# Optimization experiments

Hardware: AMD Instinct MI355X
Metric: run time of the kernel (lower is better)

Reference implementation:

```python
import jax, jax.numpy as jnp
from jax import lax
import numpy as np

D_MODEL = 1024
BATCH = 2
SEQ = 16384
DEPTH = 2
DEC_BATCH = 4
DEC_SEQ = 4096

GRID_W = 64
N_MEM = 256
EPS = 1e-6
CONV_W = 1024
CONV_K = 3
NA_HEADS = 16
NA_HEAD_DIM = 64
NA_W = NA_HEADS * NA_HEAD_DIM
NA_WIN_ROWS = 8
NA_WIN_COLS = 16
LRU_W = 1024
LRU_BLOCKS = 8
LRU_BW = LRU_W // LRU_BLOCKS
LRU_CONV_K = 4
LRU_C = 8.0
SGU_W = 1024
SGU_GROUPS = 8
SGU_GD = SGU_W // SGU_GROUPS
SGU_CHUNK = 128
MEM_HEADS = 4
MEM_HEAD_DIM = 128
MEM_W = MEM_HEADS * MEM_HEAD_DIM
N_EVEN = (DEPTH + 1) // 2
N_ODD = DEPTH // 2
EVEN_SIZES = (CONV_W, CONV_W, CONV_W, CONV_W, NA_W, NA_W, NA_W, NA_W, MEM_W, MEM_W)
ODD_SIZES = (LRU_W, LRU_W, SGU_W, SGU_W, SGU_W, MEM_W, MEM_W)
EVEN_IN = sum(EVEN_SIZES)
ODD_IN = sum(ODD_SIZES)
EVEN_OUT = CONV_W + NA_W + MEM_W
ODD_OUT = LRU_W + SGU_W + MEM_W


def rmsnorm(x, g):
    xf = x.astype(jnp.float32)
    y = xf * lax.rsqrt(jnp.mean(xf * xf, axis=-1, keepdims=True) + EPS)
    return (y * g.astype(jnp.float32)).astype(x.dtype)


def split_cols(z, sizes):
    idx = [int(s) for s in np.cumsum(sizes)[:-1]]
    return jnp.split(z, idx, axis=-1)


def depthwise_conv(x, w, b, pad_left):
    K = w.shape[0]
    T = x.shape[1]
    xp = jnp.pad(x, ((0, 0), (pad_left, K - 1 - pad_left), (0, 0)))
    y = b
    for j in range(K):
        y = y + w[j] * xp[:, j:j + T]
    return y


def neighbourhood_attention(q, k, v, rpb):
    Bsz, T, H, Dh = q.shape
    rows = T // GRID_W
    wr = min(NA_WIN_ROWS, rows)
    qg = q.reshape(Bsz, rows, GRID_W, H, Dh) * (Dh ** -0.5)
    kg = k.reshape(Bsz, rows, GRID_W, H, Dh)
    vg = v.reshape(Bsz, rows, GRID_W, H, Dh)
    col = jnp.arange(GRID_W)
    cstart = jnp.clip(col - NA_WIN_COLS // 2, 0, GRID_W - NA_WIN_COLS)
    col_ok = (col[None, :] >= cstart[:, None]) & (col[None, :] < cstart[:, None] + NA_WIN_COLS)
    dc_idx = jnp.clip(col[None, :] - col[:, None], -(NA_WIN_COLS - 1), NA_WIN_COLS - 1) + NA_WIN_COLS - 1
    rpb32 = rpb.astype(jnp.float32)

    def row_block(r):
        rstart = jnp.clip(r - wr // 2, 0, rows - wr)
        k_blk = lax.dynamic_slice_in_dim(kg, rstart, wr, axis=1)
        v_blk = lax.dynamic_slice_in_dim(vg, rstart, wr, axis=1)
        q_r = lax.dynamic_index_in_dim(qg, r, axis=1, keepdims=False)
        s = jnp.einsum('bchd,bwkhd->bhcwk', q_r, k_blk).astype(jnp.float32)
        dr_idx = rstart + jnp.arange(wr) - r + NA_WIN_ROWS - 1
        bias = rpb32[:, dr_idx[None, :, None], dc_idx[:, None, :]]
        s = jnp.where(col_ok[None, None, :, None, :], s + bias[None], -jnp.inf)
        p = jax.nn.softmax(s, axis=(-2, -1)).astype(v.dtype)
        return jnp.einsum('bhcwk,bwkhd->bchd', p, v_blk)

    out = lax.map(row_block, jnp.arange(rows))
    return jnp.moveaxis(out, 0, 1).reshape(Bsz, T, H * Dh)


def memory_attention(q, mem_k, mem_v):
    Bsz, T = q.shape[:2]
    s = jnp.einsum('bthd,bmhd->bhtm', q, mem_k).astype(jnp.float32) * (MEM_HEAD_DIM ** -0.5)
    p = jax.nn.softmax(s, axis=-1).astype(q.dtype)
    return jnp.einsum('bhtm,bmhd->bthd', p, mem_v).reshape(Bsz, T, MEM_W)


def lru_combine(c1, c2):
    a1, b1 = c1
    a2, b2 = c2
    return a1 * a2, a2 * b1 + b2


def rglru_direction(xc, wa, ba, wi, bi, lam, reverse):
    Bsz, T, _ = xc.shape
    xb = xc.reshape(Bsz, T, LRU_BLOCKS, LRU_BW)
    r = jax.nn.sigmoid(jnp.einsum('btni,nij->btnj', xb, wa.astype(jnp.float32)).reshape(Bsz, T, LRU_W) + ba.astype(jnp.float32))
    i = jax.nn.sigmoid(jnp.einsum('btni,nij->btnj', xb, wi.astype(jnp.float32)).reshape(Bsz, T, LRU_W) + bi.astype(jnp.float32))
    log_a = -LRU_C * r * jax.nn.softplus(-lam.astype(jnp.float32))
    a = jnp.exp(log_a)
    b = jnp.sqrt(-jnp.expm1(2.0 * log_a)) * (i * xc)
    _, h = lax.associative_scan(lru_combine, (a, b), axis=1, reverse=reverse)
    return h


def spatial_gating(u, v, g, ws, bs):
    Bsz, T, _ = v.shape
    vn = rmsnorm(v, g).reshape(Bsz, T // SGU_CHUNK, SGU_CHUNK, SGU_GROUPS, SGU_GD)
    mixed = jnp.einsum('gpq,bnqgd->bnpgd', ws, vn) + bs.T[None, None, :, :, None]
    return u * mixed.reshape(Bsz, T, SGU_W)


def even_mixer(h, mem_k, mem_v, w_in, conv_w, conv_b, rpb, w_out):
    Bsz, T, _ = h.shape
    bg, cg, xv, ga, q, k, v, gb, qm, gm = split_cols(h @ w_in, EVEN_SIZES)
    ya = bg * depthwise_conv(cg * xv, conv_w, conv_b, CONV_K // 2) * jax.nn.silu(ga)
    hs = (Bsz, T, NA_HEADS, NA_HEAD_DIM)
    yb = neighbourhood_attention(q.reshape(hs), k.reshape(hs), v.reshape(hs), rpb) * jax.nn.silu(gb)
    ym = memory_attention(qm.reshape(Bsz, T, MEM_HEADS, MEM_HEAD_DIM), mem_k, mem_v) * jax.nn.silu(gm)
    return jnp.concatenate([ya, yb, ym], axis=-1) @ w_out


def odd_mixer(h, mem_k, mem_v, w_in, conv_w, conv_b, lru_wa, lru_ba, lru_wi, lru_bi, lru_lam,
              sgu_g, sgu_w, sgu_b, w_out):
    Bsz, T, _ = h.shape
    xr, gc, u, v, gd, qm, gm = split_cols(h @ w_in, ODD_SIZES)
    xc = depthwise_conv(xr, conv_w, conv_b, LRU_CONV_K // 2).astype(jnp.float32)
    hc = (rglru_direction(xc, lru_wa[0], lru_ba[0], lru_wi[0], lru_bi[0], lru_lam[0], False)
          + rglru_direction(xc, lru_wa[1], lru_ba[1], lru_wi[1], lru_bi[1], lru_lam[1], True))
    yc = hc.astype(h.dtype) * jax.nn.silu(gc)
    yd = spatial_gating(u, v, sgu_g, sgu_w, sgu_b) * jax.nn.silu(gd)
    ym = memory_attention(qm.reshape(Bsz, T, MEM_HEADS, MEM_HEAD_DIM), mem_k, mem_v) * jax.nn.silu(gm)
    return jnp.concatenate([yc, yd, ym], axis=-1) @ w_out


def trunk(x, mem, norm_g, mem_norm_g, w_mem_kv, ev_w_in, ev_conv_w, ev_conv_b, ev_rpb, ev_w_out,
          od_w_in, od_conv_w, od_conv_b, od_lru_wa, od_lru_ba, od_lru_wi, od_lru_bi, od_lru_lam,
          od_sgu_g, od_sgu_w, od_sgu_b, od_w_out, final_g):
    Bsz, n_mem, _ = mem.shape
    for layer in range(DEPTH):
        mk, mv = split_cols(rmsnorm(mem, mem_norm_g[layer]) @ w_mem_kv[layer], (MEM_W, MEM_W))
        mk = mk.reshape(Bsz, n_mem, MEM_HEADS, MEM_HEAD_DIM)
        mv = mv.reshape(Bsz, n_mem, MEM_HEADS, MEM_HEAD_DIM)
        h = rmsnorm(x, norm_g[layer])
        if layer % 2 == 0:
            e = layer // 2
            x = x + even_mixer(h, mk, mv, ev_w_in[e], ev_conv_w[e], ev_conv_b[e], ev_rpb[e], ev_w_out[e])
        else:
            o = layer // 2
            x = x + odd_mixer(h, mk, mv, od_w_in[o], od_conv_w[o], od_conv_b[o], od_lru_wa[o], od_lru_ba[o],
                              od_lru_wi[o], od_lru_bi[o], od_lru_lam[o], od_sgu_g[o], od_sgu_w[o], od_sgu_b[o],
                              od_w_out[o])
    return rmsnorm(x, final_g)


def setup_inputs(seed: int = 0) -> dict:
    key = jax.random.key(seed)
    ks = jax.random.split(key, 32)
    f32 = jnp.float32

    def nrm(k, shape, scale):
        return jax.random.normal(k, shape, f32) * scale

    a0 = jax.random.uniform(ks[20], (N_ODD, 2, LRU_W), f32, minval=0.9, maxval=0.999)
    return {
        "x_prompt": nrm(ks[0], (BATCH, SEQ, D_MODEL), 1.0),
        "x_sample": nrm(ks[1], (DEC_BATCH, DEC_SEQ, D_MODEL), 1.0),
        "mem_prompt": nrm(ks[2], (BATCH, N_MEM, D_MODEL), 1.0),
        "mem_sample": nrm(ks[3], (DEC_BATCH, N_MEM, D_MODEL), 1.0),
        "norm_g": 1.0 + nrm(ks[4], (DEPTH, D_MODEL), 0.01),
        "mem_norm_g": 1.0 + nrm(ks[5], (DEPTH, D_MODEL), 0.01),
        "w_mem_kv": nrm(ks[6], (DEPTH, D_MODEL, 2 * MEM_W), D_MODEL ** -0.5),
        "ev_w_in": nrm(ks[7], (N_EVEN, D_MODEL, EVEN_IN), D_MODEL ** -0.5),
        "ev_conv_w": nrm(ks[8], (N_EVEN, CONV_K, CONV_W), CONV_K ** -0.5),
        "ev_conv_b": nrm(ks[9], (N_EVEN, CONV_W), 0.01),
        "ev_rpb": nrm(ks[10], (N_EVEN, NA_HEADS, 2 * NA_WIN_ROWS - 1, 2 * NA_WIN_COLS - 1), 0.1),
        "ev_w_out": nrm(ks[11], (N_EVEN, EVEN_OUT, D_MODEL), EVEN_OUT ** -0.5),
        "od_w_in": nrm(ks[12], (N_ODD, D_MODEL, ODD_IN), D_MODEL ** -0.5),
        "od_conv_w": nrm(ks[13], (N_ODD, LRU_CONV_K, LRU_W), LRU_CONV_K ** -0.5),
        "od_conv_b": nrm(ks[14], (N_ODD, LRU_W), 0.01),
        "od_lru_wa": nrm(ks[15], (N_ODD, 2, LRU_BLOCKS, LRU_BW, LRU_BW), LRU_BW ** -0.5),
        "od_lru_ba": nrm(ks[16], (N_ODD, 2, LRU_W), 0.1),
        "od_lru_wi": nrm(ks[17], (N_ODD, 2, LRU_BLOCKS, LRU_BW, LRU_BW), LRU_BW ** -0.5),
        "od_lru_bi": nrm(ks[18], (N_ODD, 2, LRU_W), 0.1),
        "od_lru_lam": jnp.log(a0) - jnp.log1p(-a0),
        "od_sgu_g": 1.0 + nrm(ks[21], (N_ODD, SGU_W), 0.01),
        "od_sgu_w": nrm(ks[22], (N_ODD, SGU_GROUPS, SGU_CHUNK, SGU_CHUNK), SGU_CHUNK ** -0.5),
        "od_sgu_b": 1.0 + nrm(ks[23], (N_ODD, SGU_GROUPS, SGU_CHUNK), 0.01),
        "od_w_out": nrm(ks[24], (N_ODD, ODD_OUT, D_MODEL), ODD_OUT ** -0.5),
        "final_g": 1.0 + nrm(ks[25], (D_MODEL,), 0.01),
    }


def reference(x_prompt, x_sample, mem_prompt, mem_sample, norm_g, mem_norm_g, w_mem_kv, ev_w_in, ev_conv_w,
              ev_conv_b, ev_rpb, ev_w_out, od_w_in, od_conv_w, od_conv_b, od_lru_wa, od_lru_ba, od_lru_wi,
              od_lru_bi, od_lru_lam, od_sgu_g, od_sgu_w, od_sgu_b, od_w_out, final_g):
    y_prompt = trunk(x_prompt, mem_prompt, norm_g, mem_norm_g, w_mem_kv, ev_w_in, ev_conv_w, ev_conv_b, ev_rpb,
                     ev_w_out, od_w_in, od_conv_w, od_conv_b, od_lru_wa, od_lru_ba, od_lru_wi, od_lru_bi,
                     od_lru_lam, od_sgu_g, od_sgu_w, od_sgu_b, od_w_out, final_g)
    y_sample = trunk(x_sample, mem_sample, norm_g, mem_norm_g, w_mem_kv, ev_w_in, ev_conv_w, ev_conv_b, ev_rpb,
                     ev_w_out, od_w_in, od_conv_w, od_conv_b, od_lru_wa, od_lru_ba, od_lru_wi, od_lru_bi,
                     od_lru_lam, od_sgu_g, od_sgu_w, od_sgu_b, od_w_out, final_g)
    return (y_prompt, y_sample)
```

## Files before the change

### kernel.hip

```cpp
#include <hip/hip_runtime.h>
#include <hip/hip_cooperative_groups.h>
#include <cstdio>
namespace cg = cooperative_groups;
namespace pg8 {
#define PG8_LAS __attribute__((address_space(3)))
typedef unsigned short bf16_t;
typedef short bf16x8 __attribute__((ext_vector_type(8)));
typedef float f32x4 __attribute__((ext_vector_type(4)));
typedef unsigned u32x4 __attribute__((ext_vector_type(4)));
constexpr int BM = 256, BK = 64, HALF = 128, HTB = HALF * BK * 2  , STAGE_BYTES = 8 * HTB, NXCD = 8, WGM = 8;

__host__ __device__ __forceinline__ int lds_byte(int r, int c) { const int st = (r >> 4) * 2 + (c >> 5), rr = r & 15, cc = c & 31, ob = rr * 64 + cc * 2; return st * 1024 + (ob ^ (((ob >> 9) & 1) << 5)); }
__host__ __device__ __forceinline__ void stage_rc(int b, int& R, int& C) { const int st = b / 1024, sb = b % 1024, swz = sb ^ (((sb >> 9) & 1) << 5); R = (st >> 1) * 16 + swz / 64; C = (st & 1) * 32 + (swz % 64) / 2; }
__host__ __device__ __forceinline__ int perm32(int rho) { const int n = rho >> 4, i = rho & 15; return 8 * (i >> 2) + 4 * n + (i & 3); }

struct Unit { int pm, pn; };
struct Gemm { const bf16_t* A; const bf16_t* Bt; int M, N, K; };

struct StaticOrder {
    int nM, nN, nwg, G, c;
    __host__ __device__ void init(int M, int N, int G_, int c_) { nM = M / BM; nN = N / BM; nwg = nM * nN; G = G_; c = c_; }
    __host__ __device__ bool next(int i, Unit& u) const {
        const long L = (long)i * G + c; if (L >= nwg) return false;
        int wgid = (int)L; { const int q = nwg / NXCD, r = nwg % NXCD, xcd = wgid % NXCD, off = wgid / NXCD; wgid = (xcd < r ? xcd * (q + 1) : r * (q + 1) + (xcd - r) * q) + off; }
// ... 297 lines not shown
__device__ __forceinline__ void rms_row_bf16(const float* xrow, const float* g, bf16_t* orow, int lane) {
    const f32x4* xr = (const f32x4*)xrow + lane; f32x4 v[4]; float s = 0.f;
#pragma unroll
    for (int j = 0; j < 4; ++j) { v[j] = xr[64 * j]; s += (v[j].x * v[j].x + v[j].y * v[j].y) + (v[j].z * v[j].z + v[j].w * v[j].w); }
    const float rstd = __builtin_amdgcn_rsqf(wave_sum(s) * (1.0f / 1024.0f) + EPS);
    const f32x4* gr = (const f32x4*)g + lane; u32x2_t* o8 = (u32x2_t*)orow + lane;
#pragma unroll
    for (int j = 0; j < 4; ++j) { const f32x4 gg = gr[64 * j]; u32x2_t o; o.x = pk2(v[j].x * rstd * gg.x, v[j].y * rstd * gg.y); o.y = pk2(v[j].z * rstd * gg.z, v[j].w * rstd * gg.w); o8[64 * j] = o; }
}
__device__ __forceinline__ void rms_row_f32(float* xrow, const float* g, int lane) {
    f32x4* xr = (f32x4*)xrow + lane; f32x4 v[4]; float s = 0.f;
#pragma unroll
    for (int j = 0; j < 4; ++j) { v[j] = xr[64 * j]; s += (v[j].x * v[j].x + v[j].y * v[j].y) + (v[j].z * v[j].z + v[j].w * v[j].w); }
    const float rstd = __builtin_amdgcn_rsqf(wave_sum(s) * (1.0f / 1024.0f) + EPS);
    const f32x4* gr = (const f32x4*)g + lane;
#pragma unroll
    for (int j = 0; j < 4; ++j) { const f32x4 gg = gr[64 * j]; f32x4 o; o.x = v[j].x * rstd * gg.x; o.y = v[j].y * rstd * gg.y; o.z = v[j].z * rstd * gg.z; o.w = v[j].w * rstd * gg.w; xr[64 * j] = o; }
}

__device__ __forceinline__ void conv_even_item(const bf16_t* z, const float* cw, const float* cb, bf16_t* y, int t, int T, int lane) {
    const int s = t & (T - 1);
#pragma unroll
    for (int half = 0; half < 2; ++half) {
        const int c0 = half * 512 + lane * 8;
        const bf16_t* zr = z + (size_t)t * LDZ + c0;
        const u32x4_t bg = *(const u32x4_t*)(zr), ga = *(const u32x4_t*)(zr + 3072);
        const u32x4_t cg1 = *(const u32x4_t*)(zr + 1024), xv1 = *(const u32x4_t*)(zr + 2048);
        u32x4_t cg0 = {0, 0, 0, 0}, xv0 = {0, 0, 0, 0}, cg2 = {0, 0, 0, 0}, xv2 = {0, 0, 0, 0};
        if (s > 0) { cg0 = *(const u32x4_t*)(zr - LDZ + 1024); xv0 = *(const u32x4_t*)(zr - LDZ + 2048); }
        if (s < T - 1) { cg2 = *(const u32x4_t*)(zr + LDZ + 1024); xv2 = *(const u32x4_t*)(zr + LDZ + 2048); }
        float w0[8], w1[8], w2[8], bb[8];
#pragma unroll
        for (int e = 0; e < 8; e += 4) {
            const f32x4 a = *(const f32x4*)(cw + c0 + e), b = *(const f32x4*)(cw + 1024 + c0 + e), c = *(const f32x4*)(cw + 2048 + c0 + e), d = *(const f32x4*)(cb + c0 + e);
#pragma unroll
            for (int k = 0; k < 4; ++k) { w0[e + k] = a[k]; w1[e + k] = b[k]; w2[e + k] = c[k]; bb[e + k] = d[k]; }
        }
        float o[8];
#pragma unroll
        for (int k = 0; k < 4; ++k) {
            const float p0l = bflo(cg0[k]) * bflo(xv0[k]), p0h = bfhi(cg0[k]) * bfhi(xv0[k]);
            const float p1l = bflo(cg1[k]) * bflo(xv1[k]), p1h = bfhi(cg1[k]) * bfhi(xv1[k]);
            const float p2l = bflo(cg2[k]) * bflo(xv2[k]), p2h = bfhi(cg2[k]) * bfhi(xv2[k]);
            const float cl = bb[2 * k] + w0[2 * k] * p0l + w1[2 * k] * p1l + w2[2 * k] * p2l;
            const float ch = bb[2 * k + 1] + w0[2 * k + 1] * p0h + w1[2 * k + 1] * p1h + w2[2 * k + 1] * p2h;
            o[2 * k] = bflo(bg[k]) * cl * silu(bflo(ga[k]));
            o[2 * k + 1] = bfhi(bg[k]) * ch * silu(bfhi(ga[k]));
        }
        u32x4_t w; w.x = pk2(o[0], o[1]); w.y = pk2(o[2], o[3]); w.z = pk2(o[4], o[5]); w.w = pk2(o[6], o[7]);
        *(u32x4_t*)(y + (size_t)t * LDY + c0) = w;
    }
}

__device__ __forceinline__ void conv_odd_item(const bf16_t* z, const float* cw, const float* cb, bf16_t* xc, int t, int T, int lane) {
    const int s = t & (T - 1);
#pragma unroll
    for (int half = 0; half < 2; ++half) {
        const int c0 = half * 512 + lane * 8;
        const bf16_t* zr = z + (size_t)t * LDZ + c0;
        float acc[8];
#pragma unroll
        for (int e = 0; e < 8; e += 4) { const f32x4 d = *(const f32x4*)(cb + c0 + e); acc[e] = d[0]; acc[e + 1] = d[1]; acc[e + 2] = d[2]; acc[e + 3] = d[3]; }
#pragma unroll
        for (int j = 0; j < 4; ++j) {
            const int sj = s + j - 2;
            if (sj >= 0 && sj < T) {
                const u32x4_t xv = *(const u32x4_t*)(zr + (ptrdiff_t)(j - 2) * LDZ);
                const f32x4 wa = *(const f32x4*)(cw + j * 1024 + c0), wb = *(const f32x4*)(cw + j * 1024 + c0 + 4);
                acc[0] += wa[0] * bflo(xv[0]); acc[1] += wa[1] * bfhi(xv[0]); acc[2] += wa[2] * bflo(xv[1]); acc[3] += wa[3] * bfhi(xv[1]);
                acc[4] += wb[0] * bflo(xv[2]); acc[5] += wb[1] * bfhi(xv[2]); acc[6] += wb[2] * bflo(xv[3]); acc[7] += wb[3] * bfhi(xv[3]);
            }
        }
        u32x4_t w; w.x = pk2(acc[0], acc[1]); w.y = pk2(acc[2], acc[3]); w.z = pk2(acc[4], acc[5]); w.w = pk2(acc[6], acc[7]);
        *(u32x4_t*)(xc + (size_t)t * 1024 + c0) = w;
    }
}
__device__ __forceinline__ void rstd_item(const float* part, float* rstd, int tg, int lane) {
    const float* p = part + tg * 64 + lane; float s = 0.f;
#pragma unroll
    for (int i = 0; i < 8; ++i) s += p[(size_t)i * SEG];
    rstd[tg * 64 + lane] = __builtin_amdgcn_rsqf(s * (1.0f / 1024.0f) + EPS);
}

__device__ __forceinline__ void na_item(const bf16_t* z, const bf16_t* vT, bf16_t* y, const float* rpb, int item, int T, int lane) {
    const int g = item & 3, h = (item >> 2) & 15, R = item >> 6;
    const int rows = T >> 6, seq = R / rows, r = R - seq * rows, seq_base = seq * T;
    int rstart = r - 4; rstart = rstart < 0 ? 0 : rstart; rstart = rstart > rows - 8 ? rows - 8 : rstart;
    const int wb = (g == 0) ? 0 : (g == 1) ? 8 : (g == 2) ? 24 : 32;
    const int fr = lane & 15, fq = lane >> 4;
    const bf16_t* qp = z + (size_t)(seq_base + r * 64 + g * 16 + fr) * LDZ + 4096 + h * 64 + fq * 8;
    const bf16x8 q0 = ld8(qp), q1 = ld8(qp + 32);
    const int kcolA = wb + (fr >> 2) * 8 + (fr & 3);
    const int qc = g * 16 + fr;
    int cstart = qc - 8; cstart = cstart < 0 ? 0 : cstart; cstart = cstart > 48 ? 48 : cstart;
    float s[8][8];
    float mx = -1e30f;
#pragma unroll
    for (int kr = 0; kr < 8; ++kr) {
        const bf16_t* kp = z + (size_t)(seq_base + (rstart + kr) * 64 + kcolA) * LDZ + 5120 + h * 64 + fq * 8;
        const bf16x8 k00 = ld8(kp), k01 = ld8(kp + 32), k10 = ld8(kp + 4 * LDZ), k11 = ld8(kp + 4 * LDZ + 32);
        f32x4 a0 = {0.f, 0.f, 0.f, 0.f}, a1 = {0.f, 0.f, 0.f, 0.f};
        a0 = mfma16(k00, q0, a0); a0 = mfma16(k01, q1, a0);
        a1 = mfma16(k10, q0, a1); a1 = mfma16(k11, q1, a1);
        const int dr = rstart + kr - r + 7;
        const float* bp = rpb + (h * 15 + dr) * 31 + 15;
#pragma unroll
        for (int e = 0; e < 8; ++e) {
            const int kc = wb + fq * 8 + e;
            const bool ok = (kc >= cstart) && (kc < cstart + 16);
            int dc = kc - qc; dc = dc < -15 ? -15 : dc; dc = dc > 15 ? 15 : dc;
            const float sc = (e < 4 ? a0[e & 3] : a1[e & 3]) * 0.125f + bp[dc];
            s[kr][e] = ok ? sc : -1e30f;
            mx = fmaxf(mx, s[kr][e]);
        }
    }
    mx = fmaxf(mx, __shfl_xor(mx, 16)); mx = fmaxf(mx, __shfl_xor(mx, 32));
    float sum = 0.f;
#pragma unroll
    for (int kr = 0; kr < 8; ++kr)
#pragma unroll
        for (int e = 0; e < 8; ++e) { const float p = __expf(s[kr][e] - mx); s[kr][e] = p; sum += p; }
    sum += __shfl_xor(sum, 16); sum += __shfl_xor(sum, 32);
    f32x4 o[4];
#pragma unroll
    for (int dt = 0; dt < 4; ++dt) o[dt] = (f32x4){0.f, 0.f, 0.f, 0.f};
#pragma unroll
    for (int kr = 0; kr < 8; ++kr) {
        const bf16x8 pf = pack8(s[kr]);
        const bf16_t* vp = vT + (size_t)(h * 64 + fr) * SEG + seq_base + (rstart + kr) * 64 + wb + fq * 8;
#pragma unroll
        for (int dt = 0; dt < 4; ++dt) o[dt] = mfma16(ld8(vp + (size_t)dt * 16 * SEG), pf, o[dt]);
    }
    const float inv = frcp(sum);
    const int tok = seq_base + r * 64 + g * 16 + fr;
#pragma unroll
    for (int dt = 0; dt < 4; ++dt) {
        const int d4 = dt * 16 + fq * 4;
        const u32x2_t gr = *(const u32x2_t*)(z + (size_t)tok * LDZ + 6144 + h * 64 + d4);
        u32x2_t ow;
        ow.x = pk2(o[dt][0] * inv * silu(bflo(gr.x)), o[dt][1] * inv * silu(bfhi(gr.x)));
        ow.y = pk2(o[dt][2] * inv * silu(bflo(gr.y)), o[dt][3] * inv * silu(bfhi(gr.y)));
        *(u32x2_t*)(y + (size_t)tok * LDY + 1024 + h * 64 + d4) = ow;
    }
}

__device__ __forceinline__ void mem_item(const bf16_t* z, int qcol, int gcol, const bf16_t* mk, const bf16_t* mvT, bf16_t* y, int item, int seg, int lane) {
    const int h = item & 3, tg = item >> 2, tok0 = tg * 16;
    const int mb = seg < 2 ? seg : 2 + (tok0 >> 12);
    const int fr = lane & 15, fq = lane >> 4;
    const bf16_t* qp = z + (size_t)(tok0 + fr) * LDZ + qcol + h * 128 + fq * 8;
    bf16x8 q[4];
#pragma unroll
    for (int ks = 0; ks < 4; ++ks) q[ks] = ld8(qp + ks * 32);
    const int mrowA = (fr >> 2) * 8 + (fr & 3);
    float s[8][8];
    float mx = -1e30f;
#pragma unroll
    for (int kb = 0; kb < 8; ++kb) {
        const bf16_t* kp = mk + (size_t)(mb * 256 + kb * 32 + mrowA) * 512 + h * 128 + fq * 8;
        f32x4 a0 = {0.f, 0.f, 0.f, 0.f}, a1 = {0.f, 0.f, 0.f, 0.f};
#pragma unroll
        for (int ks = 0; ks < 4; ++ks) { a0 = mfma16(ld8(kp + ks * 32), q[ks], a0); a1 = mfma16(ld8(kp + 4 * 512 + ks * 32), q[ks], a1); }
#pragma unroll
        for (int e = 0; e < 8; ++e) { s[kb][e] = (e < 4 ? a0[e & 3] : a1[e & 3]) * 0.08838834764831845f; mx = fmaxf(mx, s[kb][e]); }
    }
    mx = fmaxf(mx, __shfl_xor(mx, 16)); mx = fmaxf(mx, __shfl_xor(mx, 32));
    float sum = 0.f;
#pragma unroll
    for (int kb = 0; kb < 8; ++kb)
#pragma unroll
        for (int e = 0; e < 8; ++e) { const float p = __expf(s[kb][e] - mx); s[kb][e] = p; sum += p; }
    sum += __shfl_xor(sum, 16); sum += __shfl_xor(sum, 32);
    f32x4 o[8];
#pragma unroll
    for (int dt = 0; dt < 8; ++dt) o[dt] = (f32x4){0.f, 0.f, 0.f, 0.f};
#pragma unroll
    for (int kb = 0; kb < 8; ++kb) {
        const bf16x8 pf = pack8(s[kb]);
        const bf16_t* vp = mvT + (size_t)(h * 128 + fr) * 1536 + mb * 256 + kb * 32 + fq * 8;
#pragma unroll
        for (int dt = 0; dt < 8; ++dt) o[dt] = mfma16(ld8(vp + (size_t)dt * 16 * 1536), pf, o[dt]);
    }
    const float inv = frcp(sum);
    const int tok = tok0 + fr;
#pragma unroll
    for (int dt = 0; dt < 8; ++dt) {
        const int d4 = dt * 16 + fq * 4;
        const u32x2_t gr = *(const u32x2_t*)(z + (size_t)tok * LDZ + gcol + h * 128 + d4);
        u32x2_t ow;
        ow.x = pk2(o[dt][0] * inv * silu(bflo(gr.x)), o[dt][1] * inv * silu(bfhi(gr.x)));
        ow.y = pk2(o[dt][2] * inv * silu(bflo(gr.y)), o[dt][3] * inv * silu(bfhi(gr.y)));
        *(u32x2_t*)(y + (size_t)tok * LDY + 2048 + h * 128 + d4) = ow;
    }
}

template <int CTRL> __device__ __forceinline__ float dppf(float oldv, float src) {
    return __int_as_float(__builtin_amdgcn_update_dpp(__float_as_int(oldv), __float_as_int(src), CTRL, 0xf, 0xf, false));
}
template <int DIR> __device__ __forceinline__ void scan16(float& A, float& B) {
    constexpr int BASE = DIR == 0 ? 0x110 : 0x100;
    { const float ap = dppf<BASE + 1>(1.f, A), bp = dppf<BASE + 1>(0.f, B); B = A * bp + B; A = A * ap; }
    { const float ap = dppf<BASE + 2>(1.f, A), bp = dppf<BASE + 2>(0.f, B); B = A * bp + B; A = A * ap; }
    { const float ap = dppf<BASE + 4>(1.f, A), bp = dppf<BASE + 4>(0.f, B); B = A * bp + B; A = A * ap; }
    { const float ap = dppf<BASE + 8>(1.f, A), bp = dppf<BASE + 8>(0.f, B); B = A * bp + B; A = A * ap; }
}
struct LruW { bf16x8 Wa[4], Wi[4]; float ba[4], bi[4], c8[4]; };
template <int DIR, bool FINAL> __device__ __forceinline__ void lru_tile(const bf16_t* xc, const LruW& W, int tok, int blk, int ch4, int lane, float (&hin)[4], float (&arun)[4], float (&hout)[4]) {
    const int fq = lane >> 4;
    const bf16_t* xp = xc + (size_t)tok * 1024 + blk * 128 + fq * 8;
    f32x4 accR = {0.f, 0.f, 0.f, 0.f}, accI = {0.f, 0.f, 0.f, 0.f};
#pragma unroll
    for (int ks = 0; ks < 4; ++ks) { const bf16x8 X = ld8(xp + ks * 32); accR = mfma16(W.Wa[ks], X, accR); accI = mfma16(W.Wi[ks], X, accI); }
    const u32x2_t xr = *(const u32x2_t*)(xc + (size_t)tok * 1024 + ch4);
    const float xv[4] = {bflo(xr.x), bfhi(xr.x), bflo(xr.y), bfhi(xr.y)};
    const int src = (lane & 48) + (DIR == 0 ? 15 : 0);
#pragma unroll
    for (int jj = 0; jj < 4; ++jj) {
        const float rg = sigm(accR[jj] + W.ba[jj]), ig = sigm(accI[jj] + W.bi[jj]);
        const float la = W.c8[jj] * rg;
        float A = __expf(la);
        float B = __builtin_amdgcn_sqrtf(fmaxf(1.0f - A * A, 0.f)) * (ig * xv[jj]);
        scan16<DIR>(A, B);
        const float hval = A * hin[jj] + B;
        hout[jj] = hval;
        hin[jj] = __shfl(hval, src);
        if (!FINAL) arun[jj] *= __shfl(A, src);
    }
}
template <bool FINAL> __device__ __forceinline__ void lru_item(const bf16_t* xc, const bf16_t* z, const bf16_t* lruw, const float* ba_, const float* bi_, const float* lam_,
                                                               float* agg, const float* carry, bf16_t* y, int item, int lane) {
    const int cgi = item & 63, chunk = item >> 6, blk = cgi >> 3, w = cgi & 7;
    const int fr = lane & 15, fq = lane >> 4;
    const int ch4 = blk * 128 + w * 16 + fq * 4;
    float hf[8][4];
#pragma unroll
    for (int dir = 0; dir < 2; ++dir) {
        LruW W;
        const bf16_t* wa = lruw + ((size_t)((0 * 2 + dir) * 8 + blk) * 128 + w * 16 + fr) * 128 + fq * 8;
        const bf16_t* wi = lruw + ((size_t)((1 * 2 + dir) * 8 + blk) * 128 + w * 16 + fr) * 128 + fq * 8;
#pragma unroll
        for (int ks = 0; ks < 4; ++ks) { W.Wa[ks] = ld8(wa + ks * 32); W.Wi[ks] = ld8(wi + ks * 32); }
        float hin[4], arun[4];
#pragma unroll
        for (int jj = 0; jj < 4; ++jj) {
            W.ba[jj] = ba_[dir * 1024 + ch4 + jj]; W.bi[jj] = bi_[dir * 1024 + ch4 + jj];
            const float lam = lam_[dir * 1024 + ch4 + jj];
            W.c8[jj] = -8.0f * log1pf(__expf(-lam));
            hin[jj] = FINAL ? carry[(size_t)(dir * 128 + chunk) * 1024 + ch4 + jj] : 0.f;
            arun[jj] = 1.f;
        }
#pragma unroll
        for (int step = 0; step < 8; ++step) {
            const int tt = dir == 0 ? step : 7 - step;
            const int tok = chunk * 128 + tt * 16 + fr;
            float hv[4];
            if (dir == 0) lru_tile<0, FINAL>(xc, W, tok, blk, ch4, lane, hin, arun, hv);
            else lru_tile<1, FINAL>(xc, W, tok, blk, ch4, lane, hin, arun, hv);
            if (FINAL) {
                if (dir == 0) {
#pragma unroll
                    for (int jj = 0; jj < 4; ++jj) hf[tt][jj] = hv[jj];
                } else {
                    const u32x2_t gr = *(const u32x2_t*)(z + (size_t)tok * LDZ + 1024 + ch4);
                    const float gc[4] = {bflo(gr.x), bfhi(gr.x), bflo(gr.y), bfhi(gr.y)};
                    float o[4];
#pragma unroll
                    for (int jj = 0; jj < 4; ++jj) o[jj] = (hf[tt][jj] + hv[jj]) * silu(gc[jj]);
                    u32x2_t ow; ow.x = pk2(o[0], o[1]); ow.y = pk2(o[2], o[3]);
                    *(u32x2_t*)(y + (size_t)tok * LDY + ch4) = ow;
                }
            }
        }
        if (!FINAL && fr == 0) {
#pragma unroll
            for (int jj = 0; jj < 4; ++jj) { float2 v; v.x = arun[jj]; v.y = hin[jj]; *(float2*)(agg + ((size_t)(dir * 128 + chunk) * 1024 + ch4 + jj) * 2) = v; }
// ... 57 lines not shown
    cg::grid_group grid = cg::this_grid();
    PG8_LAS unsigned char* lds = (PG8_LAS unsigned char*)shm;
    const int G = gridDim.x, NW = G * 8;
#define FRESH_TID() int tid = threadIdx.x; asm volatile("" : "+v"(tid)); const int lane = tid & 63, wid = tid >> 6, gw = blockIdx.x * 8 + wid; (void)lane; (void)gw
    unsigned char* ws = P.ws;
    bf16_t* WIN_E = (bf16_t*)(ws + WS_WIN_E); bf16_t* WIN_O = (bf16_t*)(ws + WS_WIN_O);
    bf16_t* WOUT_E = (bf16_t*)(ws + WS_WOUT_E); bf16_t* WOUT_O = (bf16_t*)(ws + WS_WOUT_O);
    bf16_t* WKV = (bf16_t*)(ws + WS_WKV); bf16_t* LRUW = (bf16_t*)(ws + WS_LRUW); bf16_t* SGUW = (bf16_t*)(ws + WS_SGUW);
    bf16_t* MEMN = (bf16_t*)(ws + WS_MEMN); bf16_t* MK = (bf16_t*)(ws + WS_MK); bf16_t* MVT = (bf16_t*)(ws + WS_MVT);
    bf16_t* H = (bf16_t*)(ws + WS_H); bf16_t* Z = (bf16_t*)(ws + WS_Z); bf16_t* VT = (bf16_t*)(ws + WS_VT); bf16_t* Y = (bf16_t*)(ws + WS_Y);
    float* AGG = (float*)(ws + WS_AGG); float* CARRY = (float*)(ws + WS_CARRY); float* RSTD = (float*)(ws + WS_RSTD); float* PART = (float*)(ws + WS_PART);

    unsigned* BAR = (unsigned*)(ws + WS_BAR);
    volatile LAS unsigned* xst = (volatile LAS unsigned*)(lds + 131072);
    {
        FRESH_TID();
        if (tid < 2) xst[tid] = 0u;
        if (blockIdx.x == 0) for (int i = tid; i < XCD_BAR_WORDS; i += 512) BAR[i] = 0u;
        float* scr = (float*)shm;
        constexpr int I0 = 16 * 144, I1 = 16 * 96, I2 = 40 * 16, I3 = 40 * 16, I4 = 256, I5 = 256, I6 = 64, I7 = 64;
        constexpr int NIT = I0 + I1 + I2 + I3 + I4 + I5 + I6 + I7;
        for (int it = blockIdx.x; it < NIT; it += G) {
            int r = it;
            if (r < I0) { transpose_tile(P.in[7], 1024, 9216, WIN_E, r, scr); continue; } r -= I0;
            if (r < I1) { transpose_tile(P.in[12], 1024, 6144, WIN_O, r, scr); continue; } r -= I1;
            if (r < I2) { transpose_tile(P.in[11], 2560, 1024, WOUT_E, r, scr); continue; } r -= I2;
            if (r < I3) { transpose_tile(P.in[23], 2560, 1024, WOUT_O, r, scr); continue; } r -= I3;
            if (r < I4) { transpose_tile(P.in[6], 1024, 1024, WKV, r, scr); continue; } r -= I4;
            if (r < I5) { transpose_tile(P.in[6] + (size_t)1024 * 1024, 1024, 1024, WKV + (size_t)1024 * 1024, r, scr); continue; } r -= I5;
            if (r < I6) { const int m = r >> 2; transpose_tile(P.in[15] + (size_t)m * 16384, 128, 128, LRUW + (size_t)m * 16384, r & 3, scr); continue; } r -= I6;
            { const int m = r >> 2; transpose_tile(P.in[17] + (size_t)m * 16384, 128, 128, LRUW + (size_t)(16 + m) * 16384, r & 3, scr); }
        }
        for (int i = blockIdx.x * 512 + tid; i < 8 * 128 * 128; i += G * 512) SGUW[i] = f2bf(P.in[21][i]);
        for (int it = gw; it < 2 * 1536; it += NW) {
            const int l = it / 1536, row = it - l * 1536;
            const float* src = row < 512 ? P.in[2] + (size_t)row * 1024 : P.in[3] + (size_t)(row - 512) * 1024;
            rms_row_bf16(src, P.in[5] + l * 1024, MEMN + ((size_t)l * 1536 + row) * 1024, lane);
        }
    }

    grid.sync();
    const XcdBarrier xb = xcd_barrier_post(BAR, xst);
    for (int seg = 0; seg < 3; ++seg) {
        const float* xin = seg < 2 ? P.in[0] + (size_t)seg * SEG * 1024 : P.in[1];
        float* xout = P.out + (size_t)seg * SEG * 1024;
        const int T = seg < 2 ? 16384 : 4096, nseq = seg < 2 ? 1 : 4;

        { FRESH_TID();
        for (int it = gw; it < SEG; it += NW) rms_row_bf16(xin + (size_t)it * 1024, P.in[4], H + (size_t)it * 1024, lane); }
        xcd_barrier(xb);

        {
            pg8::Gemm g; g.A = H; g.Bt = WIN_E; g.M = SEG; g.N = 8192; g.K = 1024;
            pg8::SkipOrder S; S.init(SEG, 8192, G, blockIdx.x); S.skip_from = 24; S.skip_n = 4;
            pg8::EpiZ E; E.O = Z; E.ldc = LDZ; E.skip_from = 24; E.skip_n = 4; E.colsq = nullptr; E.colsq_ld = 0;
            pg8::gemm_phase(lds, g, S, E);
        }
        {
            pg8::Gemm g; g.A = WIN_E + (size_t)6144 * 1024; g.Bt = H; g.M = 1024; g.N = SEG; g.K = 1024;
            pg8::SkipOrder S; S.init(1024, SEG, G, blockIdx.x); S.skip_from = 1 << 20; S.skip_n = 0;
            pg8::EpiZ E; E.O = VT; E.ldc = SEG; E.skip_from = 1 << 20; E.skip_n = 0; E.colsq = nullptr; E.colsq_ld = 0;
            pg8::gemm_phase(lds, g, S, E);
        }
        if (seg == 0) {
#pragma unroll 1
            for (int l = 0; l < 2; ++l) {
                {
                    pg8::Gemm g; g.A = MEMN + (size_t)l * 1536 * 1024; g.Bt = WKV + (size_t)l * 1024 * 1024; g.M = 1536; g.N = 512; g.K = 1024;
                    pg8::SkipOrder S; S.init(1536, 512, G, (blockIdx.x + G - (32 * l) % G) % G); S.skip_from = 1 << 20; S.skip_n = 0;
                    pg8::EpiZ E; E.O = MK + (size_t)l * 1536 * 512; E.ldc = 512; E.skip_from = 1 << 20; E.skip_n = 0; E.colsq = nullptr; E.colsq_ld = 0;
                    pg8::gemm_phase(lds, g, S, E);
                }
                {
                    pg8::Gemm g; g.A = WKV + (size_t)l * 1024 * 1024 + (size_t)512 * 1024; g.Bt = MEMN + (size_t)l * 1536 * 1024; g.M = 512; g.N = 1536; g.K = 1024;
                    pg8::SkipOrder S; S.init(512, 1536, G, (blockIdx.x + G - (32 * l + 16) % G) % G); S.skip_from = 1 << 20; S.skip_n = 0;
                    pg8::EpiZ E; E.O = MVT + (size_t)l * 512 * 1536; E.ldc = 1536; E.skip_from = 1 << 20; E.skip_n = 0; E.colsq = nullptr; E.colsq_ld = 0;
                    pg8::gemm_phase(lds, g, S, E);
                }
            }
        }
        xcd_barrier(xb);

        { FRESH_TID();
        for (int it = gw; it < 16384 + 4096 + 16384; it += NW) {
            if (it < 16384) na_item(Z, VT, Y, P.in[10], it, T, lane);
            else if (it < 16384 + 4096) mem_item(Z, 7168, 7680, MK, MVT, Y, it - 16384, seg, lane);
            else conv_even_item(Z, P.in[8], P.in[9], Y, it - 20480, T, lane);
        } }
        xcd_barrier(xb);

        {
            pg8::Gemm g; g.A = Y; g.Bt = WOUT_E; g.M = SEG; g.N = 1024; g.K = 2560;
            pg8::StaticOrder S; S.init(SEG, 1024, G, blockIdx.x);
            pg8::EpiRes E; E.xin = xin; E.out = xout;
            pg8::gemm_phase(lds, g, S, E);
        }
        xcd_barrier(xb);

        { FRESH_TID();
        for (int it = gw; it < SEG; it += NW) rms_row_bf16(xout + (size_t)it * 1024, P.in[4] + 1024, H + (size_t)it * 1024, lane); }
        xcd_barrier(xb);

        {
            pg8::Gemm g; g.A = H; g.Bt = WIN_O; g.M = SEG; g.N = 5120; g.K = 1024;
            pg8::SkipOrder S; S.init(SEG, 5120, G, blockIdx.x); S.skip_from = 12; S.skip_n = 4;
            pg8::EpiZ E; E.O = Z; E.ldc = LDZ; E.skip_from = 12; E.skip_n = 4; E.colsq = nullptr; E.colsq_ld = 0;
            pg8::gemm_phase(lds, g, S, E);
        }
        {
            pg8::Gemm g; g.A = WIN_O + (size_t)3072 * 1024; g.Bt = H; g.M = 1024; g.N = SEG; g.K = 1024;
            pg8::SkipOrder S; S.init(1024, SEG, G, blockIdx.x); S.skip_from = 1 << 20; S.skip_n = 0;
            pg8::EpiZ E; E.O = VT; E.ldc = SEG; E.skip_from = 1 << 20; E.skip_n = 0; E.colsq = PART; E.colsq_ld = SEG;
            pg8::gemm_phase(lds, g, S, E);
        }
        xcd_barrier(xb);

        { FRESH_TID();
        for (int it = gw; it < SEG + 256; it += NW) {
            if (it < SEG) conv_odd_item(Z, P.in[13], P.in[14], H, it, T, lane);
            else rstd_item(PART, RSTD, it - SEG, lane);
        } }
        xcd_barrier(xb);

        { FRESH_TID();
        for (int it = gw; it < 8192 + 8192 + 4096; it += NW) {
            if (it < 8192) lru_item<false>(H, Z, LRUW, P.in[16], P.in[18], P.in[19], AGG, CARRY, Y, it, lane);
            else if (it < 16384) sgu_item(VT, RSTD, Z, SGUW, P.in[20], P.in[22], Y, it - 8192, lane);
            else mem_item(Z, 4096, 4608, MK + (size_t)1536 * 512, MVT + (size_t)512 * 1536, Y, it - 16384, seg, lane);
        } }
        xcd_barrier(xb);

        { FRESH_TID(); carry_phase(AGG, CARRY, nseq, blockIdx.x * 512 + tid, G * 512); }
        xcd_barrier(xb);

        { FRESH_TID();
        for (int it = gw; it < 8192; it += NW) lru_item<true>(H, Z, LRUW, P.in[16], P.in[18], P.in[19], AGG, CARRY, Y, it, lane); }
        xcd_barrier(xb);

        {
            pg8::Gemm g; g.A = Y; g.Bt = WOUT_O; g.M = SEG; g.N = 1024; g.K = 2560;
            pg8::StaticOrder S; S.init(SEG, 1024, G, blockIdx.x);
            pg8::EpiRes E; E.xin = xout; E.out = xout;
            pg8::gemm_phase(lds, g, S, E);
        }
        xcd_barrier(xb);

        { FRESH_TID();
        for (int it = gw; it < SEG; it += NW) rms_row_f32(xout + (size_t)it * 1024, P.in[24], lane); }
    }
}

extern "C" void kernel_launch(void* const* d_in, const int* in_sizes, int n_in, void* d_out, int out_size, void* d_ws, size_t ws_size, hipStream_t stream) {
    static int grid_blocks = 0;
    if (grid_blocks == 0) {
        if (n_in != 25 || ws_size < WS_END) { fprintf(stderr, "kernel_launch: need 25 inputs and %zu bytes of workspace; got %d, %zu\n", (size_t)WS_END, n_in, ws_size); grid_blocks = -1; return; }
        int dev = 0, cus = 0, per_cu = 0;
        hipGetDevice(&dev);
        hipDeviceGetAttribute(&cus, hipDeviceAttributeMultiprocessorCount, dev);
        hipFuncSetAttribute((const void*)fwd_megakernel, hipFuncAttributeMaxDynamicSharedMemorySize, LDS_BYTES);
        hipOccupancyMaxActiveBlocksPerMultiprocessor(&per_cu, (const void*)fwd_megakernel, 512, LDS_BYTES);
        if (per_cu < 1) { fprintf(stderr, "kernel_launch: occupancy query says %d blocks per CU\n", per_cu); grid_blocks = -1; return; }
        grid_blocks = cus;
    }
    if (grid_blocks < 0) return;
    Params p{};
    for (int i = 0; i < 25; ++i) p.in[i] = (const float*)d_in[i];
    p.out = (float*)d_out; p.ws = (unsigned char*)d_ws;
    void* args[] = {&p};
    hipError_t e = hipLaunchCooperativeKernel((const void*)fwd_megakernel, dim3(grid_blocks), dim3(512), args, LDS_BYTES, stream);
    if (e != hipSuccess) fprintf(stderr, "cooperative launch failed: %s (grid %d)\n", hipGetErrorString(e), grid_blocks);
}
```

Before: 4.741 ms.

## Stage memory K/V per head in LDS, block-cooperative mem attention, preload NA operands

Memory cross-attention moves from one wave per 16-token item to one block per 256-token range and head. The block stages that head's 256-row K slice and transposed V slice into swizzled LDS once, then each wave reads them from LDS instead of re-fetching them from global memory. Neighbourhood attention now keeps the relative-position bias table in LDS, hoists its mask and index math out of the inner loop, and issues all K, V and gate loads up front to raise memory-level parallelism. The trade is much higher register pressure in na_item, extra __syncthreads, and a less even item balance across blocks in these phases.

```diff
diff --git a/kernel.hip b/kernel.hip
--- a/kernel.hip
+++ b/kernel.hip
@@ -403,38 +403,49 @@
     rstd[tg * 64 + lane] = __builtin_amdgcn_rsqf(s * (1.0f / 1024.0f) + EPS);
 }
 
-__device__ __forceinline__ void na_item(const bf16_t* z, const bf16_t* vT, bf16_t* y, const float* rpb, int item, int T, int lane) {
+__device__ __forceinline__ void na_item(const bf16_t* z, const bf16_t* vT, bf16_t* y, const LAS float* rpbL, int item, int T, int lane) {
     const int g = item & 3, h = (item >> 2) & 15, R = item >> 6;
     const int rows = T >> 6, seq = R / rows, r = R - seq * rows, seq_base = seq * T;
     int rstart = r - 4; rstart = rstart < 0 ? 0 : rstart; rstart = rstart > rows - 8 ? rows - 8 : rstart;
     const int wb = (g == 0) ? 0 : (g == 1) ? 8 : (g == 2) ? 24 : 32;
     const int fr = lane & 15, fq = lane >> 4;
-    const bf16_t* qp = z + (size_t)(seq_base + r * 64 + g * 16 + fr) * LDZ + 4096 + h * 64 + fq * 8;
+    const int tok = seq_base + r * 64 + g * 16 + fr;
+    const bf16_t* qp = z + (size_t)tok * LDZ + 4096 + h * 64 + fq * 8;
     const bf16x8 q0 = ld8(qp), q1 = ld8(qp + 32);
     const int kcolA = wb + (fr >> 2) * 8 + (fr & 3);
+    const bf16_t* kp0 = z + (size_t)(seq_base + rstart * 64 + kcolA) * LDZ + 5120 + h * 64 + fq * 8;
+    bf16x8 kf[8][4];
+#pragma unroll
+    for (int kr = 0; kr < 8; ++kr) { const bf16_t* kp = kp0 + (size_t)kr * 64 * LDZ; kf[kr][0] = ld8(kp); kf[kr][1] = ld8(kp + 32); kf[kr][2] = ld8(kp + 4 * LDZ); kf[kr][3] = ld8(kp + 4 * LDZ + 32); }
     const int qc = g * 16 + fr;
     int cstart = qc - 8; cstart = cstart < 0 ? 0 : cstart; cstart = cstart > 48 ? 48 : cstart;
+    int dcs[8]; bool oks[8];
+#pragma unroll
+    for (int e = 0; e < 8; ++e) { const int kc = wb + fq * 8 + e; oks[e] = (kc >= cstart) && (kc < cstart + 16); int dc = kc - qc; dc = dc < -15 ? -15 : dc; dc = dc > 15 ? 15 : dc; dcs[e] = dc + 15; }
+    const LAS float* bp0 = rpbL + (h * 15 + rstart - r + 7) * 31;
     float s[8][8];
     float mx = -1e30f;
 #pragma unroll
     for (int kr = 0; kr < 8; ++kr) {
-        const bf16_t* kp = z + (size_t)(seq_base + (rstart + kr) * 64 + kcolA) * LDZ + 5120 + h * 64 + fq * 8;
-        const bf16x8 k00 = ld8(kp), k01 = ld8(kp + 32), k10 = ld8(kp + 4 * LDZ), k11 = ld8(kp + 4 * LDZ + 32);
         f32x4 a0 = {0.f, 0.f, 0.f, 0.f}, a1 = {0.f, 0.f, 0.f, 0.f};
-        a0 = mfma16(k00, q0, a0); a0 = mfma16(k01, q1, a0);
-        a1 = mfma16(k10, q0, a1); a1 = mfma16(k11, q1, a1);
-        const int dr = rstart + kr - r + 7;
-        const float* bp = rpb + (h * 15 + dr) * 31 + 15;
+        a0 = mfma16(kf[kr][0], q0, a0); a0 = mfma16(kf[kr][1], q1, a0);
+        a1 = mfma16(kf[kr][2], q0, a1); a1 = mfma16(kf[kr][3], q1, a1);
 #pragma unroll
         for (int e = 0; e < 8; ++e) {
-            const int kc = wb + fq * 8 + e;
-            const bool ok = (kc >= cstart) && (kc < cstart + 16);
-            int dc = kc - qc; dc = dc < -15 ? -15 : dc; dc = dc > 15 ? 15 : dc;
-            const float sc = (e < 4 ? a0[e & 3] : a1[e & 3]) * 0.125f + bp[dc];
-            s[kr][e] = ok ? sc : -1e30f;
+            const float sc = (e < 4 ? a0[e & 3] : a1[e & 3]) * 0.125f + bp0[kr * 31 + dcs[e]];
+            s[kr][e] = oks[e] ? sc : -1e30f;
             mx = fmaxf(mx, s[kr][e]);
         }
     }
+    const bf16_t* vp0 = vT + (size_t)(h * 64 + fr) * SEG + seq_base + rstart * 64 + wb + fq * 8;
+    bf16x8 vf[8][4];
+#pragma unroll
+    for (int kr = 0; kr < 8; ++kr)
+#pragma unroll
+        for (int dt = 0; dt < 4; ++dt) vf[kr][dt] = ld8(vp0 + kr * 64 + (size_t)dt * 16 * SEG);
+    u32x2_t gr[4];
+#pragma unroll
+    for (int dt = 0; dt < 4; ++dt) gr[dt] = *(const u32x2_t*)(z + (size_t)tok * LDZ + 6144 + h * 64 + dt * 16 + fq * 4);
     mx = fmaxf(mx, __shfl_xor(mx, 16)); mx = fmaxf(mx, __shfl_xor(mx, 32));
     float sum = 0.f;
 #pragma unroll
@@ -448,70 +459,91 @@
 #pragma unroll
     for (int kr = 0; kr < 8; ++kr) {
         const bf16x8 pf = pack8(s[kr]);
-        const bf16_t* vp = vT + (size_t)(h * 64 + fr) * SEG + seq_base + (rstart + kr) * 64 + wb + fq * 8;
-#pragma unroll
-        for (int dt = 0; dt < 4; ++dt) o[dt] = mfma16(ld8(vp + (size_t)dt * 16 * SEG), pf, o[dt]);
+#pragma unroll
+        for (int dt = 0; dt < 4; ++dt) o[dt] = mfma16(vf[kr][dt], pf, o[dt]);
     }
     const float inv = frcp(sum);
-    const int tok = seq_base + r * 64 + g * 16 + fr;
 #pragma unroll
     for (int dt = 0; dt < 4; ++dt) {
         const int d4 = dt * 16 + fq * 4;
-        const u32x2_t gr = *(const u32x2_t*)(z + (size_t)tok * LDZ + 6144 + h * 64 + d4);
         u32x2_t ow;
-        ow.x = pk2(o[dt][0] * inv * silu(bflo(gr.x)), o[dt][1] * inv * silu(bfhi(gr.x)));
-        ow.y = pk2(o[dt][2] * inv * silu(bflo(gr.y)), o[dt][3] * inv * silu(bfhi(gr.y)));
+        ow.x = pk2(o[dt][0] * inv * silu(bflo(gr[dt].x)), o[dt][1] * inv * silu(bfhi(gr[dt].x)));
+        ow.y = pk2(o[dt][2] * inv * silu(bflo(gr[dt].y)), o[dt][3] * inv * silu(bfhi(gr[dt].y)));
         *(u32x2_t*)(y + (size_t)tok * LDY + 1024 + h * 64 + d4) = ow;
     }
 }
 
-__device__ __forceinline__ void mem_item(const bf16_t* z, int qcol, int gcol, const bf16_t* mk, const bf16_t* mvT, bf16_t* y, int item, int seg, int lane) {
-    const int h = item & 3, tg = item >> 2, tok0 = tg * 16;
-    const int mb = seg < 2 ? seg : 2 + (tok0 >> 12);
-    const int fr = lane & 15, fq = lane >> 4;
-    const bf16_t* qp = z + (size_t)(tok0 + fr) * LDZ + qcol + h * 128 + fq * 8;
-    bf16x8 q[4];
-#pragma unroll
-    for (int ks = 0; ks < 4; ++ks) q[ks] = ld8(qp + ks * 32);
+__device__ __forceinline__ void mem_unit(const bf16_t* z, int qcol, int gcol, const bf16_t* mk, const bf16_t* mvT, bf16_t* y, int unit, int seg, LAS unsigned char* lds, int tid) {
+    const int h = unit & 3, range = unit >> 2, tokr = range * 256;
+    const int mb = seg < 2 ? seg : 2 + (tokr >> 12);
+    const int lane = tid & 63, wid = tid >> 6, fr = lane & 15, fq = lane >> 4;
+    __syncthreads();
+#pragma unroll
+    for (int i = 0; i < 8; ++i) {
+        const int idx = tid + 512 * i, rho = idx >> 4, c = idx & 15, f = (rho & 3) | (((rho >> 3) & 3) << 2);
+        const u32x4_t v = *(const u32x4_t*)(mk + (size_t)(mb * 256 + rho) * 512 + h * 128 + c * 8);
+        *(LAS u32x4_t*)(lds + rho * 256 + ((c ^ f) << 4)) = v;
+    }
+#pragma unroll
+    for (int i = 0; i < 8; ++i) {
+        const int idx = tid + 512 * i, d = idx >> 5, c = idx & 31;
+        const u32x4_t v = *(const u32x4_t*)(mvT + (size_t)(h * 128 + d) * 1536 + mb * 256 + c * 8);
+        *(LAS u32x4_t*)(lds + 65536 + d * 512 + ((c ^ (d & 15)) << 4)) = v;
+    }
+    __syncthreads();
     const int mrowA = (fr >> 2) * 8 + (fr & 3);
-    float s[8][8];
-    float mx = -1e30f;
-#pragma unroll
-    for (int kb = 0; kb < 8; ++kb) {
-        const bf16_t* kp = mk + (size_t)(mb * 256 + kb * 32 + mrowA) * 512 + h * 128 + fq * 8;
-        f32x4 a0 = {0.f, 0.f, 0.f, 0.f}, a1 = {0.f, 0.f, 0.f, 0.f};
-#pragma unroll
-        for (int ks = 0; ks < 4; ++ks) { a0 = mfma16(ld8(kp + ks * 32), q[ks], a0); a1 = mfma16(ld8(kp + 4 * 512 + ks * 32), q[ks], a1); }
-#pragma unroll
-        for (int e = 0; e < 8; ++e) { s[kb][e] = (e < 4 ? a0[e & 3] : a1[e & 3]) * 0.08838834764831845f; mx = fmaxf(mx, s[kb][e]); }
-    }
-    mx = fmaxf(mx, __shfl_xor(mx, 16)); mx = fmaxf(mx, __shfl_xor(mx, 32));
-    float sum = 0.f;
-#pragma unroll
-    for (int kb = 0; kb < 8; ++kb)
-#pragma unroll
-        for (int e = 0; e < 8; ++e) { const float p = __expf(s[kb][e] - mx); s[kb][e] = p; sum += p; }
-    sum += __shfl_xor(sum, 16); sum += __shfl_xor(sum, 32);
-    f32x4 o[8];
-#pragma unroll
-    for (int dt = 0; dt < 8; ++dt) o[dt] = (f32x4){0.f, 0.f, 0.f, 0.f};
-#pragma unroll
-    for (int kb = 0; kb < 8; ++kb) {
-        const bf16x8 pf = pack8(s[kb]);
-        const bf16_t* vp = mvT + (size_t)(h * 128 + fr) * 1536 + mb * 256 + kb * 32 + fq * 8;
-#pragma unroll
-        for (int dt = 0; dt < 8; ++dt) o[dt] = mfma16(ld8(vp + (size_t)dt * 16 * 1536), pf, o[dt]);
-    }
-    const float inv = frcp(sum);
-    const int tok = tok0 + fr;
-#pragma unroll
-    for (int dt = 0; dt < 8; ++dt) {
-        const int d4 = dt * 16 + fq * 4;
-        const u32x2_t gr = *(const u32x2_t*)(z + (size_t)tok * LDZ + gcol + h * 128 + d4);
-        u32x2_t ow;
-        ow.x = pk2(o[dt][0] * inv * silu(bflo(gr.x)), o[dt][1] * inv * silu(bfhi(gr.x)));
-        ow.y = pk2(o[dt][2] * inv * silu(bflo(gr.y)), o[dt][3] * inv * silu(bfhi(gr.y)));
-        *(u32x2_t*)(y + (size_t)tok * LDY + 2048 + h * 128 + d4) = ow;
+    const LAS unsigned char* kbase = lds + mrowA * 256 + ((fq ^ (fr & 3)) << 4);
+    const LAS unsigned char* vbase = lds + 65536 + fr * 512 + ((fq ^ (fr & 3)) << 4);
+    const int hi = fr >> 2;
+#pragma unroll 1
+    for (int gi = 0; gi < 2; ++gi) {
+        const int tok = tokr + (wid + 8 * gi) * 16 + fr;
+        const bf16_t* qp = z + (size_t)tok * LDZ + qcol + h * 128 + fq * 8;
+        bf16x8 q[4];
+#pragma unroll
+        for (int ks = 0; ks < 4; ++ks) q[ks] = ld8(qp + ks * 32);
+        u32x2_t gr[8];
+#pragma unroll
+        for (int dt = 0; dt < 8; ++dt) gr[dt] = *(const u32x2_t*)(z + (size_t)tok * LDZ + gcol + h * 128 + dt * 16 + fq * 4);
+        float s[8][8];
+        float mx = -1e30f;
+#pragma unroll
+        for (int kb = 0; kb < 8; ++kb) {
+            f32x4 a0 = {0.f, 0.f, 0.f, 0.f}, a1 = {0.f, 0.f, 0.f, 0.f};
+#pragma unroll
+            for (int ks = 0; ks < 4; ++ks) {
+                const LAS unsigned char* kp = kbase + kb * 8192 + ((ks ^ hi) << 6);
+                a0 = mfma16(*(const LAS bf16x8*)kp, q[ks], a0); a1 = mfma16(*(const LAS bf16x8*)(kp + 1024), q[ks], a1);
+            }
+#pragma unroll
+            for (int e = 0; e < 8; ++e) { s[kb][e] = (e < 4 ? a0[e & 3] : a1[e & 3]) * 0.08838834764831845f; mx = fmaxf(mx, s[kb][e]); }
+        }
+        mx = fmaxf(mx, __shfl_xor(mx, 16)); mx = fmaxf(mx, __shfl_xor(mx, 32));
+        float sum = 0.f;
+#pragma unroll
+        for (int kb = 0; kb < 8; ++kb)
+#pragma unroll
+            for (int e = 0; e < 8; ++e) { const float p = __expf(s[kb][e] - mx); s[kb][e] = p; sum += p; }
+        sum += __shfl_xor(sum, 16); sum += __shfl_xor(sum, 32);
+        f32x4 o[8];
+#pragma unroll
+        for (int dt = 0; dt < 8; ++dt) o[dt] = (f32x4){0.f, 0.f, 0.f, 0.f};
+#pragma unroll
+        for (int kb = 0; kb < 8; ++kb) {
+            const bf16x8 pf = pack8(s[kb]);
+            const LAS unsigned char* vp = vbase + (((kb ^ hi) & 7) << 6);
+#pragma unroll
+            for (int dt = 0; dt < 8; ++dt) o[dt] = mfma16(*(const LAS bf16x8*)(vp + dt * 8192), pf, o[dt]);
+        }
+        const float inv = frcp(sum);
+#pragma unroll
+        for (int dt = 0; dt < 8; ++dt) {
+            const int d4 = dt * 16 + fq * 4;
+            u32x2_t ow;
+            ow.x = pk2(o[dt][0] * inv * silu(bflo(gr[dt].x)), o[dt][1] * inv * silu(bfhi(gr[dt].x)));
+            ow.y = pk2(o[dt][2] * inv * silu(bflo(gr[dt].y)), o[dt][3] * inv * silu(bfhi(gr[dt].y)));
+            *(u32x2_t*)(y + (size_t)tok * LDY + 2048 + h * 128 + d4) = ow;
+        }
     }
 }
 
@@ -735,10 +767,14 @@
         xcd_barrier(xb);
 
         { FRESH_TID();
-        for (int it = gw; it < 16384 + 4096 + 16384; it += NW) {
-            if (it < 16384) na_item(Z, VT, Y, P.in[10], it, T, lane);
-            else if (it < 16384 + 4096) mem_item(Z, 7168, 7680, MK, MVT, Y, it - 16384, seg, lane);
-            else conv_even_item(Z, P.in[8], P.in[9], Y, it - 20480, T, lane);
+        for (int u = blockIdx.x; u < 256; u += G) mem_unit(Z, 7168, 7680, MK, MVT, Y, u, seg, lds, tid);
+        __syncthreads();
+        LAS float* rpbL = (LAS float*)lds;
+        for (int i = tid; i < 16 * 15 * 31; i += 512) rpbL[i] = P.in[10][i];
+        __syncthreads();
+        for (int it = gw; it < 16384 + 16384; it += NW) {
+            if (it < 16384) na_item(Z, VT, Y, rpbL, it, T, lane);
+            else conv_even_item(Z, P.in[8], P.in[9], Y, it - 16384, T, lane);
         } }
         xcd_barrier(xb);
 
@@ -776,10 +812,10 @@
         xcd_barrier(xb);
 
         { FRESH_TID();
-        for (int it = gw; it < 8192 + 8192 + 4096; it += NW) {
+        for (int u = blockIdx.x; u < 256; u += G) mem_unit(Z, 4096, 4608, MK + (size_t)1536 * 512, MVT + (size_t)512 * 1536, Y, u, seg, lds, tid);
+        for (int it = gw; it < 8192 + 8192; it += NW) {
             if (it < 8192) lru_item<false>(H, Z, LRUW, P.in[16], P.in[18], P.in[19], AGG, CARRY, Y, it, lane);
-            else if (it < 16384) sgu_item(VT, RSTD, Z, SGUW, P.in[20], P.in[22], Y, it - 8192, lane);
-            else mem_item(Z, 4096, 4608, MK + (size_t)1536 * 512, MVT + (size_t)512 * 1536, Y, it - 16384, seg, lane);
+            else sgu_item(VT, RSTD, Z, SGUW, P.in[20], P.in[22], Y, it - 8192, lane);
         } }
         xcd_barrier(xb);
 
```

Result: faster. 4.391 ms (-7.4%).
